# Performance work log

Measured on AMD Instinct MI355X. Metric: run time of the kernel, lower is better.

The kernel has to match this reference:

```python
import jax, jax.numpy as jnp
from jax import lax

D_MODEL = 1024
BATCH = 2
SEQ = 8192
DEPTH = 4

HEAD_DIM = 128
N_Q_HEADS = 8
N_KV_HEADS = 2
Q_PER_KV = N_Q_HEADS // N_KV_HEADS
ATTN_WIDTH = N_Q_HEADS * HEAD_DIM
KV_WIDTH = N_KV_HEADS * HEAD_DIM
WINDOW = 128
BLOCK = 128
ROPE_THETA = 10000.0

D_RNN = D_MODEL
N_RNN_BLOCKS = 8
RNN_BLOCK_W = D_RNN // N_RNN_BLOCKS
CONV_W = 4
LRU_C = 8.0

N_IN = ATTN_WIDTH + 2 * KV_WIDTH + 2 * D_RNN + 2 * D_MODEL
SPLITS = [ATTN_WIDTH,
          ATTN_WIDTH + KV_WIDTH,
          ATTN_WIDTH + 2 * KV_WIDTH,
          ATTN_WIDTH + 2 * KV_WIDTH + D_RNN,
          ATTN_WIDTH + 2 * KV_WIDTH + 2 * D_RNN,
          ATTN_WIDTH + 2 * KV_WIDTH + 2 * D_RNN + D_MODEL]

N_GROUPS = 4
EXPERTS_PER_GROUP = 8
N_EXPERTS = N_GROUPS * EXPERTS_PER_GROUP
TOP_K = 2
D_EXPERT = 512
MOE_BLOCK = 128

ALPHA = (2 * DEPTH) ** 0.25
BETA = (8 * DEPTH) ** -0.25
LN_EPS = 1e-5


def layer_norm(x, g, b):
    xf = x.astype(jnp.float32)
    mu = xf.mean(-1, keepdims=True)
    var = jnp.square(xf - mu).mean(-1, keepdims=True)
    y = (xf - mu) * lax.rsqrt(var + LN_EPS) * g.astype(jnp.float32) + b.astype(jnp.float32)
    return y.astype(x.dtype)


def rope(t):
    S = t.shape[1]
    inv = ROPE_THETA ** (-jnp.arange(0, HEAD_DIM, 2, dtype=jnp.float32) / HEAD_DIM)
    ang = jnp.arange(S, dtype=jnp.float32)[:, None] * inv[None, :]
    cos = jnp.cos(ang)[None, :, None, :]
    sin = jnp.sin(ang)[None, :, None, :]
    tf = t.astype(jnp.float32)
    t1, t2 = tf[..., : HEAD_DIM // 2], tf[..., HEAD_DIM // 2:]
    return jnp.concatenate([t1 * cos - t2 * sin, t2 * cos + t1 * sin], axis=-1).astype(t.dtype)


def window_attention(q, k, v, sink):
    B, S = q.shape[0], q.shape[1]
    nb = S // BLOCK
    qb = q.reshape(B, nb, BLOCK, N_KV_HEADS, Q_PER_KV, HEAD_DIM)

    def neighbours(t):
        tp = jnp.pad(t, ((0, 0), (BLOCK, BLOCK), (0, 0), (0, 0)))
        tp = tp.reshape(B, nb + 2, BLOCK, N_KV_HEADS, HEAD_DIM)
        return jnp.concatenate([tp[:, :-2], tp[:, 1:-1], tp[:, 2:]], axis=2)

    kw, vw = neighbours(k), neighbours(v)
    s = jnp.einsum('bnqhgd,bnkhd->bnhgqk', qb, kw,
                   preferred_element_type=jnp.float32) * (HEAD_DIM ** -0.5)
    qi = jnp.arange(BLOCK)[:, None]
    kj = jnp.arange(3 * BLOCK)[None, :]
    rel = kj - BLOCK - qi
    kpos = jnp.arange(nb)[:, None, None] * BLOCK + kj[None] - BLOCK
    mask = (jnp.abs(rel) <= WINDOW)[None] & (kpos >= 0) & (kpos < S)
    s = jnp.where(mask[None, :, None, None], s, -1e30)
    sk = sink.astype(jnp.float32).reshape(1, 1, N_KV_HEADS, Q_PER_KV, 1, 1)
    m = jnp.maximum(s.max(-1, keepdims=True), sk)
    p = jnp.exp(s - m)
    denom = p.sum(-1, keepdims=True) + jnp.exp(sk - m)
    p = (p / denom).astype(v.dtype)
    o = jnp.einsum('bnhgqk,bnkhd->bnqhgd', p, vw)
    return o.reshape(B, S, ATTN_WIDTH)


def centred_conv(x, w, b):
    S = x.shape[1]
    left = CONV_W // 2
    xp = jnp.pad(x, ((0, 0), (left, CONV_W - 1 - left), (0, 0)))
    y = xp[:, 0:S] * w[0]
    for tap in range(1, CONV_W):
        y = y + xp[:, tap:tap + S] * w[tap]
    return y + b


def block_diag(x, w, b):
    B, S = x.shape[0], x.shape[1]
    y = jnp.einsum('bsnc,ncd->bsnd', x.reshape(B, S, N_RNN_BLOCKS, RNN_BLOCK_W), w)
    return y.reshape(B, S, D_RNN) + b


def linear_scan(a, u):
    def comb(left, right):
        a1, b1 = left
        a2, b2 = right
        return a1 * a2, a2 * b1 + b2
    _, h = lax.associative_scan(comb, (a, u), axis=1)
    return h


def rg_lru(xc, w_r, b_r, w_i, b_i, lam, reverse):
    r = jax.nn.sigmoid(block_diag(xc, w_r, b_r).astype(jnp.float32))
    i = jax.nn.sigmoid(block_diag(xc, w_i, b_i).astype(jnp.float32))
    log_a = -LRU_C * r * jax.nn.softplus(-lam.astype(jnp.float32))
    a = jnp.exp(log_a)
    mult = jnp.sqrt(-jnp.expm1(2.0 * log_a))
    u = xc.astype(jnp.float32) * i * mult
    if reverse:
        h = jnp.flip(linear_scan(jnp.flip(a, 1), jnp.flip(u, 1)), 1)
    else:
        h = linear_scan(a, u)
    return h


def mixer(x, w_in, w_sink, w_conv, b_conv, w_rec_gate, b_rec_gate, w_in_gate, b_in_gate,
          lru_lambda, w_attn_o, w_rnn_o, w_out):
    B, S = x.shape[0], x.shape[1]
    z = x @ w_in
    q, k, v, xr, yr, ga, gr = jnp.split(z, SPLITS, axis=-1)
    q = rope(q.reshape(B, S, N_Q_HEADS, HEAD_DIM))
    k = rope(k.reshape(B, S, N_KV_HEADS, HEAD_DIM))
    v = v.reshape(B, S, N_KV_HEADS, HEAD_DIM)
    y_attn = window_attention(q, k, v, w_sink) @ w_attn_o

    xc = centred_conv(xr, w_conv, b_conv)
    h = (rg_lru(xc, w_rec_gate[0], b_rec_gate[0], w_in_gate[0], b_in_gate[0], lru_lambda[0], False)
         + rg_lru(xc, w_rec_gate[1], b_rec_gate[1], w_in_gate[1], b_in_gate[1], lru_lambda[1], True))
    y_rnn = (h.astype(x.dtype) * jax.nn.gelu(yr, approximate=True)) @ w_rnn_o

    merged = jax.nn.sigmoid(ga) * y_attn + jax.nn.sigmoid(gr) * y_rnn
    return merged @ w_out


def hier_moe(x, w_rg, b_rg, w_re, b_re, w_g, w_u, w_d):
    B, S, D = x.shape
    T = B * S
    xt = x.reshape(T, D)
    g_prob = jax.nn.softmax((xt @ w_rg + b_rg).astype(jnp.float32), axis=-1)
    g_val, g_idx = lax.top_k(g_prob, 1)
    e_logits = (xt @ w_re + b_re).astype(jnp.float32).reshape(T, N_GROUPS, EXPERTS_PER_GROUP)
    e_in_group = jnp.take_along_axis(e_logits, g_idx[:, :, None], axis=1)[:, 0]
    top_l, top_i = lax.top_k(e_in_group, TOP_K)
    gate = jax.nn.softmax(top_l, axis=-1) * g_val

    eid = (g_idx * EXPERTS_PER_GROUP + top_i).reshape(-1)
    tok = jnp.repeat(jnp.arange(T, dtype=jnp.int32), TOP_K)
    wt = gate.reshape(-1).astype(x.dtype)
    n_assign = T * TOP_K
    order = jnp.argsort(eid)
    se = eid[order]
    counts = jnp.bincount(eid, length=N_EXPERTS)
    starts = jnp.cumsum(counts) - counts
    pcounts = (counts + MOE_BLOCK - 1) // MOE_BLOCK * MOE_BLOCK
    pends = jnp.cumsum(pcounts)
    pstarts = pends - pcounts
    dest = pstarts[se] + jnp.arange(n_assign, dtype=jnp.int32) - starts[se]
    n_blocks = -(-n_assign // MOE_BLOCK) + N_EXPERTS
    n_rows = n_blocks * MOE_BLOCK
    buf_tok = jnp.full((n_rows,), T, jnp.int32).at[dest].set(tok[order])
    buf_w = jnp.zeros((n_rows,), x.dtype).at[dest].set(wt[order])
    block_e = jnp.minimum(jnp.searchsorted(pends, jnp.arange(n_blocks) * MOE_BLOCK, side='right'),
                          N_EXPERTS - 1)
    x_pad = jnp.concatenate([xt, jnp.zeros((1, D), xt.dtype)], axis=0)
    xb = x_pad[buf_tok].reshape(n_blocks, MOE_BLOCK, D)

    def expert_block(args):
        xblk, e = args
        hid = jax.nn.silu(xblk @ w_g[e]) * (xblk @ w_u[e])
        return hid @ w_d[e]

    yb = lax.map(expert_block, (xb, block_e)).reshape(n_rows, D) * buf_w[:, None]
    out = jnp.zeros((T + 1, D), x.dtype).at[buf_tok].add(yb)[:T]
    return out.reshape(B, S, D)


def setup_inputs(seed: int = 0) -> dict:
    key = jax.random.key(seed)
    ks = jax.random.split(key, 24)
    f32 = jnp.float32

    def nrm(k, shape, scale):
        return jax.random.normal(k, shape, f32) * scale

    x = nrm(ks[0], (BATCH, SEQ, D_MODEL), 1.0)
    col_scale = jnp.concatenate([jnp.ones((ATTN_WIDTH + KV_WIDTH,), f32),
                                 jnp.full((KV_WIDTH,), BETA, f32),
                                 jnp.ones((2 * D_RNN + 2 * D_MODEL,), f32)])
    w_in = nrm(ks[1], (DEPTH, D_MODEL, N_IN), D_MODEL ** -0.5) * col_scale
    w_sink = nrm(ks[2], (DEPTH, N_Q_HEADS), 0.5)
    w_conv = nrm(ks[3], (DEPTH, CONV_W, D_RNN), CONV_W ** -0.5)
    b_conv = nrm(ks[4], (DEPTH, D_RNN), 0.02)
    w_rec_gate = nrm(ks[5], (DEPTH, 2, N_RNN_BLOCKS, RNN_BLOCK_W, RNN_BLOCK_W), RNN_BLOCK_W ** -0.5)
    b_rec_gate = nrm(ks[6], (DEPTH, 2, D_RNN), 0.02)
    w_in_gate = nrm(ks[7], (DEPTH, 2, N_RNN_BLOCKS, RNN_BLOCK_W, RNN_BLOCK_W), RNN_BLOCK_W ** -0.5)
    b_in_gate = nrm(ks[8], (DEPTH, 2, D_RNN), 0.02)
    u = jax.random.uniform(ks[9], (DEPTH, 2, D_RNN), f32, 0.9, 0.999)
    s = u ** (1.0 / LRU_C)
    lru_lambda = jnp.log(s) - jnp.log1p(-s)
    w_attn_o = nrm(ks[10], (DEPTH, ATTN_WIDTH, D_MODEL), ATTN_WIDTH ** -0.5 * BETA)
    w_rnn_o = nrm(ks[11], (DEPTH, D_RNN, D_MODEL), D_RNN ** -0.5 * BETA)
    w_out = nrm(ks[12], (DEPTH, D_MODEL, D_MODEL), D_MODEL ** -0.5 * BETA)
    ln_g = 1.0 + nrm(ks[13], (DEPTH, 2, D_MODEL), 0.02)
    ln_b = nrm(ks[14], (DEPTH, 2, D_MODEL), 0.02)
    w_router_group = nrm(ks[15], (DEPTH, D_MODEL, N_GROUPS), D_MODEL ** -0.5)
    b_router_group = nrm(ks[16], (DEPTH, N_GROUPS), 0.01)
    w_router_expert = nrm(ks[17], (DEPTH, D_MODEL, N_EXPERTS), D_MODEL ** -0.5)
    b_router_expert = nrm(ks[18], (DEPTH, N_EXPERTS), 0.01)
    w_exp_gate = nrm(ks[19], (DEPTH, N_EXPERTS, D_MODEL, D_EXPERT), D_MODEL ** -0.5)
    w_exp_up = nrm(ks[20], (DEPTH, N_EXPERTS, D_MODEL, D_EXPERT), D_MODEL ** -0.5 * BETA)
    w_exp_down = nrm(ks[21], (DEPTH, N_EXPERTS, D_EXPERT, D_MODEL), D_EXPERT ** -0.5 * BETA)
    return {"x": x, "w_in": w_in, "w_sink": w_sink, "w_conv": w_conv, "b_conv": b_conv,
            "w_rec_gate": w_rec_gate, "b_rec_gate": b_rec_gate,
            "w_in_gate": w_in_gate, "b_in_gate": b_in_gate, "lru_lambda": lru_lambda,
            "w_attn_o": w_attn_o, "w_rnn_o": w_rnn_o, "w_out": w_out,
            "ln_g": ln_g, "ln_b": ln_b,
            "w_router_group": w_router_group, "b_router_group": b_router_group,
            "w_router_expert": w_router_expert, "b_router_expert": b_router_expert,
            "w_exp_gate": w_exp_gate, "w_exp_up": w_exp_up, "w_exp_down": w_exp_down}


def reference(x, w_in, w_sink, w_conv, b_conv, w_rec_gate, b_rec_gate, w_in_gate, b_in_gate,
              lru_lambda, w_attn_o, w_rnn_o, w_out, ln_g, ln_b,
              w_router_group, b_router_group, w_router_expert, b_router_expert,
              w_exp_gate, w_exp_up, w_exp_down):
    for l in range(DEPTH):
        mix = mixer(x, w_in[l], w_sink[l], w_conv[l], b_conv[l], w_rec_gate[l], b_rec_gate[l],
                    w_in_gate[l], b_in_gate[l], lru_lambda[l], w_attn_o[l], w_rnn_o[l], w_out[l])
        x = layer_norm(ALPHA * x + mix, ln_g[l, 0], ln_b[l, 0])
        ffn = hier_moe(x, w_router_group[l], b_router_group[l], w_router_expert[l], b_router_expert[l],
                       w_exp_gate[l], w_exp_up[l], w_exp_down[l])
        x = layer_norm(ALPHA * x + ffn, ln_g[l, 1], ln_b[l, 1])
    return x
```

## Files before the change

kernel.hip:

```cpp
#include <hip/hip_runtime.h>
#include <hip/hip_bf16.h>
#include <cstdio>
#include <cstdint>

#ifndef MK_ONE_LAUNCH
#define MK_ONE_LAUNCH 1
#endif
#ifndef EN_ATTN
#define EN_ATTN 1
#endif
#ifndef EN_RNN
#define EN_RNN 1
#endif
#ifndef EN_MOE
#define EN_MOE 1
#endif

constexpr int DM = 1024, NBATCH = 2, SEQ = 8192, TOK = NBATCH * SEQ, DEPTH = 4;
constexpr int HD = 128, NQH = 8, NKVH = 2, KVW = NKVH * HD, WIN = 128;
constexpr int NIN = 5632;
constexpr int NEXP = 32, DEXP = 512, MOE_ROWS_MAX = 40960, MOE_TILES_MAX = 160;
constexpr float ALPHA = 1.6817928305074292f;
constexpr float LN_EPS = 1e-5f;
constexpr int CHUNK = 128, NCHUNK = SEQ / CHUNK;
// ... 540 lines not shown

constexpr int LDS_BYTES = 147456;

#define GAS __attribute__((address_space(1)))
#define LAS __attribute__((address_space(3)))
typedef unsigned short bf16raw;
typedef unsigned v4u __attribute__((ext_vector_type(4)));
typedef unsigned v2u __attribute__((ext_vector_type(2)));
typedef float f32x4 __attribute__((ext_vector_type(4)));
typedef float f32x2 __attribute__((ext_vector_type(2)));
typedef short bf16x8 __attribute__((ext_vector_type(8)));
#define LDS_WAIT() asm volatile("s_waitcnt lgkmcnt(0)" ::: "memory")
__device__ __forceinline__ unsigned f2bf(float f) { unsigned u = __builtin_bit_cast(unsigned, f); return (u + 0x7fffu + ((u >> 16) & 1u)) >> 16; }
__device__ __forceinline__ unsigned pk2(float lo, float hi) { return f2bf(lo) | (f2bf(hi) << 16); }
__device__ __forceinline__ float bflo(unsigned w) { return __builtin_bit_cast(float, w << 16); }
__device__ __forceinline__ float bfhi(unsigned w) { return __builtin_bit_cast(float, w & 0xffff0000u); }
__device__ __forceinline__ float wave_sum(float v) {
#pragma unroll
    for (int o = 1; o < 64; o <<= 1) v += __shfl_xor(v, o);
    return v;
}

#define XB_TMO      128
#define XB_XCNT(j)  (256  + 64 * (j))
#define XB_XSUB(j)  (1280 + 64 * (j))
#define XB_XGEN(j)  (2304 + 64 * (j))
#define XB_TOP      3328
#define XB_TOPGEN   3392
#define XCD_BAR_WORDS 3456
#define XB_SPIN_CAP (1u << 18)

__device__ __forceinline__ unsigned xb_ld(unsigned* p)              { return __hip_atomic_load(p, __ATOMIC_RELAXED, __HIP_MEMORY_SCOPE_AGENT); }
__device__ __forceinline__ unsigned xb_add(unsigned* p, unsigned v) { return __hip_atomic_fetch_add(p, v, __ATOMIC_RELAXED, __HIP_MEMORY_SCOPE_AGENT); }
__device__ __forceinline__ unsigned xb_xcc_id() { return (unsigned)__builtin_amdgcn_s_getreg((3 << 11) | 20) & 0xFu; }
#define XB_SPIN(cond, bar) do { unsigned _sp = 0; while (cond) { __builtin_amdgcn_s_sleep(1); \
    if ((++_sp & 255u) == 0u) { if (xb_ld(&(bar)[XB_TMO])) break; if (_sp > XB_SPIN_CAP) { atomicAdd(&(bar)[XB_TMO], 1u); break; } } } } while (0)

struct XcdBarrier {
    unsigned* bar; unsigned x;
    volatile LAS unsigned* st;
};

__device__ __forceinline__ XcdBarrier xcd_barrier_post(unsigned* bar, volatile LAS unsigned* st) {
    XcdBarrier b; b.bar = bar; b.x = xb_xcc_id(); b.st = st;
    if (threadIdx.x == 0) (void)xb_add(&bar[XB_XCNT(b.x)], 1u);
    return b;
}
__device__ __forceinline__ void xcd_barrier_complete(unsigned* bar, unsigned x, unsigned& nloc, unsigned& nx) {
    const unsigned G = gridDim.x * gridDim.y * gridDim.z;
    unsigned sum, cnt, mine, sp = 0u;
    for (;;) {
        sum = 0u; cnt = 0u; mine = 0u;
#pragma unroll
        for (unsigned j = 0; j < 16; ++j) { const unsigned c = xb_ld(&bar[XB_XCNT(j)]); sum += c; cnt += (c > 0u) ? 1u : 0u; mine = (j == x) ? c : mine; }
        if (sum == G) break;
        __builtin_amdgcn_s_sleep(1);
        if ((++sp & 255u) == 0u) { if (xb_ld(&bar[XB_TMO])) break; if (sp > XB_SPIN_CAP) { atomicAdd(&bar[XB_TMO], 1u); break; } }
    }
    nloc = mine > 0u ? mine : 1u; nx = cnt > 0u ? cnt : 1u;
}

__device__ __forceinline__ void xcd_barrier(const XcdBarrier& b) {
    asm volatile("s_waitcnt vmcnt(0)" ::: "memory");
    __syncthreads();
    if (threadIdx.x == 0) {
        unsigned* bar = b.bar;
        __builtin_amdgcn_s_waitcnt(0);
        unsigned nloc = b.st[0], nx = b.st[1];
        if (nloc == 0u) { xcd_barrier_complete(bar, b.x, nloc, nx); b.st[0] = nloc; b.st[1] = nx; }
        const unsigned old = xb_add(&bar[XB_XSUB(b.x)], 1u);
        const unsigned gen = old / nloc;
        if (old + 1u == (gen + 1u) * nloc) {
            __builtin_amdgcn_fence(__ATOMIC_RELEASE, "agent");
            asm volatile("s_waitcnt vmcnt(0)" ::: "memory");
            const unsigned og = xb_add(&bar[XB_TOP], 1u);
            const unsigned tg = og / nx;
            if (og + 1u == (tg + 1u) * nx) xb_add(&bar[XB_TOPGEN], 1u);
            else XB_SPIN(xb_ld(&bar[XB_TOPGEN]) == tg, bar);
            __builtin_amdgcn_fence(__ATOMIC_ACQUIRE, "agent");
            xb_add(&bar[XB_XGEN(b.x)], 1u);
            asm volatile("s_waitcnt vmcnt(0)" ::: "memory");
        } else {
            XB_SPIN(xb_ld(&bar[XB_XGEN(b.x)]) == gen, bar);
            __builtin_amdgcn_fence(__ATOMIC_ACQUIRE, "agent");
            asm volatile("s_waitcnt vmcnt(0)" ::: "memory");
        }
    }
    __syncthreads();
}
template <int MAP> __device__ __forceinline__ int dest_row(int n, int aux) {
    if (MAP == 1) { if (n >= 1280) return n; const int hb = n & ~127, d = n & 127, dd = d & 63; return hb + 32 * (dd >> 4) + 8 * ((dd >> 2) & 3) + 4 * (d >> 6) + (dd & 3); }
    if (MAP == 2) return 256 * (n >> 7) + 128 * aux + (n & 127);
    return n;
}
template <int MAP> __device__ __forceinline__ void p0_transpose_item(const float* W, int K, int N, bf16raw* WT, int aux, LAS float* scr, int item, int lane) {
    const int nblk = N / 32, kb = item / nblk, nb = item % nblk, k0 = 64 * kb, n0 = 32 * nb;
    float t[32];
#pragma unroll
    for (int i = 0; i < 32; ++i) { const int kk = 2 * i + (lane >> 5); t[i] = __builtin_nontemporal_load(W + (size_t)(k0 + kk) * N + n0 + (lane & 31)); }
#pragma unroll
    for (int i = 0; i < 32; ++i) { const int kk = 2 * i + (lane >> 5); scr[kk * 33 + (lane & 31)] = t[i]; }
    LDS_WAIT(); asm volatile("" ::: "memory");
    const int c = lane & 7;
#pragma unroll
    for (int j = 0; j < 4; ++j) { const int n = (lane >> 3) + 8 * j; const LAS float* s = scr + (8 * c) * 33 + n;
        v4u o; o.x = pk2(s[0 * 33], s[1 * 33]); o.y = pk2(s[2 * 33], s[3 * 33]); o.z = pk2(s[4 * 33], s[5 * 33]); o.w = pk2(s[6 * 33], s[7 * 33]);
        *(v4u*)(WT + (size_t)dest_row<MAP>(n0 + n, aux) * K + k0 + 8 * c) = o; }
    LDS_WAIT(); asm volatile("" ::: "memory");
}
struct Ptrs {
    const float* in[22]; float* out; unsigned char* ws;
};
__device__ __forceinline__ void p0_prologue(const Ptrs& P, LAS unsigned char* lds, int vcu, int G, int wave, int lane) {
    LAS float* scr = (LAS float*)(lds + wave * 16384);
    const int gw = vcu * NWAVES + wave, NGW = G * NWAVES;
    bf16raw* WIN = (bf16raw*)(P.ws + WS_WIN); bf16raw* WAO = (bf16raw*)(P.ws + WS_WAO); bf16raw* WRO = (bf16raw*)(P.ws + WS_WRO); bf16raw* WOUT = (bf16raw*)(P.ws + WS_WOUT);
    bf16raw* WG = (bf16raw*)(P.ws + WS_WG); bf16raw* WGU = (bf16raw*)(P.ws + WS_WGU); bf16raw* WD = (bf16raw*)(P.ws + WS_WD);
    constexpr int I_IN = 16 * (NIN / 32);
    constexpr int I_SQ = 16 * 32;
    constexpr int I_G = 2 * 4;
    constexpr int I_E = 16 * 16;
    constexpr int N_IN = DEPTH * I_IN, N_SQ = DEPTH * I_SQ, N_G = DEPTH * 16 * I_G, N_E = DEPTH * NEXP * I_E;
    constexpr int NITEMS = N_IN + 3 * N_SQ + 2 * N_G + 3 * N_E;
    for (int it = gw; it < NITEMS; it += NGW) {
        int r = it;
        if (r < N_IN) { const int l = r / I_IN; p0_transpose_item<1>(P.in[1] + (size_t)l * DM * NIN, DM, NIN, WIN + (size_t)l * NIN * DM, 0, scr, r % I_IN, lane); continue; } r -= N_IN;
        if (r < N_SQ) { const int l = r / I_SQ; p0_transpose_item<0>(P.in[10] + (size_t)l * DM * DM, DM, DM, WAO + (size_t)l * DM * DM, 0, scr, r % I_SQ, lane); continue; } r -= N_SQ;
        if (r < N_SQ) { const int l = r / I_SQ; p0_transpose_item<0>(P.in[11] + (size_t)l * DM * DM, DM, DM, WRO + (size_t)l * DM * DM, 0, scr, r % I_SQ, lane); continue; } r -= N_SQ;
        if (r < N_SQ) { const int l = r / I_SQ; p0_transpose_item<0>(P.in[12] + (size_t)l * DM * DM, DM, DM, WOUT + (size_t)l * DM * DM, 0, scr, r % I_SQ, lane); continue; } r -= N_SQ;
        if (r < 2 * N_G) { const int gate = r / N_G; r -= gate * N_G; const int mat = r / I_G;
            const int l = mat >> 4, dir = (mat >> 3) & 1, n = mat & 7;
            p0_transpose_item<0>(P.in[gate ? 7 : 5] + (size_t)mat * 16384, 128, 128, WG + ((size_t)((l * 2 + dir) * 2 + gate) * 8 + n) * 16384, 0, scr, r % I_G, lane); continue; } r -= 2 * N_G;
        if (r < 2 * N_E) { const int s = r / N_E; r -= s * N_E; const int le = r / I_E;
            p0_transpose_item<2>(P.in[s ? 20 : 19] + (size_t)le * DM * DEXP, DM, DEXP, WGU + (size_t)le * 1024 * DM, s, scr, r % I_E, lane); continue; } r -= 2 * N_E;
        { const int le = r / I_E; p0_transpose_item<0>(P.in[21] + (size_t)le * DEXP * DM, DEXP, DM, WD + (size_t)le * DM * DEXP, 0, scr, r % I_E, lane); }
    }
    const int gt = gw * 64 + lane, NGT = NGW * 64;
    float* rc = (float*)(P.ws + WS_RCOS); float* rs = (float*)(P.ws + WS_RSIN);
    for (int i = gt; i < SEQ * 64; i += NGT) { const int t = i >> 6, f = i & 63;
        const float inv = (float)pow(10000.0, -(double)f / 64.0); const float ang = (float)t * inv;
        rc[i] = (float)cos((double)ang); rs[i] = (float)sin((double)ang); }
    float* sp = (float*)(P.ws + WS_SP);
    for (int i = gt; i < DEPTH * 2 * 1024; i += NGT) { const double lam = (double)P.in[9][i]; sp[i] = (float)(8.0 * log1p(exp(-lam))); }
    float* wr = (float*)(P.ws + WS_WR);
    for (int i = gt; i < DEPTH * 36 * 1024; i += NGT) { const int l = i / (36 * 1024), o = (i / 1024) % 36, k = i & 1023;
        wr[i] = o < 4 ? P.in[15][((size_t)l * 1024 + k) * 4 + o] : P.in[17][((size_t)l * 1024 + k) * 32 + (o - 4)]; }
    bf16raw* XB = (bf16raw*)(P.ws + WS_XB);
    for (int i = gt; i < TOK * DM / 8; i += NGT) { const f32x4 a = *(const f32x4*)(P.in[0] + (size_t)i * 8), b = *(const f32x4*)(P.in[0] + (size_t)i * 8 + 4);
        v4u o; o.x = pk2(a[0], a[1]); o.y = pk2(a[2], a[3]); o.z = pk2(b[0], b[1]); o.w = pk2(b[2], b[3]); *(v4u*)(XB + (size_t)i * 8) = o; }
}

constexpr int XC_LD = 272;
constexpr int SCAN_XC = 0, SCAN_OUT = 128 * XC_LD, OUT_LD = 528;
__device__ __forceinline__ float one_minus_exp(float x) {
    float p = 1.f + x * (1.f / 7.f); p = 1.f + x * (1.f / 6.f) * p; p = 1.f + x * 0.2f * p; p = 1.f + x * 0.25f * p; p = 1.f + x * (1.f / 3.f) * p; p = 1.f + x * 0.5f * p;
    const float small = -x * p, big = 1.f - __builtin_amdgcn_exp2f(1.4426950408889634f * x);
    return x > -0.3f ? small : big;
}
typedef float f32x4s __attribute__((ext_vector_type(4)));
template <bool PASS2>
__device__ __forceinline__ void scan_unit(const Ptrs& P, LAS unsigned char* lds, int l, int b, int ch, int n, int tid, int wave, int lane) {
    const bf16raw* XR = (const bf16raw*)(P.ws + WS_XR);
    const int t0 = ch * CHUNK;
    {
        const int cg = tid & 15, tl = tid >> 4, c0 = n * 128 + cg * 8;
        float xv[7][8];
#pragma unroll
        for (int i = 0; i < 7; ++i) { const int t = t0 + 4 * tl - 2 + i;
            v4u raw = {0u, 0u, 0u, 0u};
            if (t >= 0 && t < SEQ) raw = *(const v4u*)(XR + ((size_t)(b * SEQ + t)) * 1024 + c0);
            xv[i][0] = bflo(raw.x); xv[i][1] = bfhi(raw.x); xv[i][2] = bflo(raw.y); xv[i][3] = bfhi(raw.y); xv[i][4] = bflo(raw.z); xv[i][5] = bfhi(raw.z); xv[i][6] = bflo(raw.w); xv[i][7] = bfhi(raw.w); }
        const float* wc = P.in[3] + (size_t)l * 4 * 1024 + c0; const float* bc = P.in[4] + (size_t)l * 1024 + c0;
        float w[4][8], bb[8];
#pragma unroll
        for (int tap = 0; tap < 4; ++tap) { const f32x4 a = *(const f32x4*)(wc + tap * 1024), c = *(const f32x4*)(wc + tap * 1024 + 4);
            w[tap][0] = a[0]; w[tap][1] = a[1]; w[tap][2] = a[2]; w[tap][3] = a[3]; w[tap][4] = c[0]; w[tap][5] = c[1]; w[tap][6] = c[2]; w[tap][7] = c[3]; }
        { const f32x4 a = *(const f32x4*)bc, c = *(const f32x4*)(bc + 4); bb[0] = a[0]; bb[1] = a[1]; bb[2] = a[2]; bb[3] = a[3]; bb[4] = c[0]; bb[5] = c[1]; bb[6] = c[2]; bb[7] = c[3]; }
#pragma unroll
        for (int j = 0; j < 4; ++j) { float o[8];
#pragma unroll
            for (int e = 0; e < 8; ++e) o[e] = bb[e] + w[0][e] * xv[j][e] + w[1][e] * xv[j + 1][e] + w[2][e] * xv[j + 2][e] + w[3][e] * xv[j + 3][e];
            v4u pk; pk.x = pk2(o[0], o[1]); pk.y = pk2(o[2], o[3]); pk.z = pk2(o[4], o[5]); pk.w = pk2(o[6], o[7]);
            *(LAS v4u*)(lds + SCAN_XC + (4 * tl + j) * XC_LD + cg * 16) = pk; }
    }
    __syncthreads();
    const int col = lane & 15, q = lane >> 4, dcol = 16 * wave + col, gc = n * 128 + dcol;
    const bf16raw* WG = (const bf16raw*)(P.ws + WS_WG);
    bf16x8 Bf[2][2][4];
    float br[2], bi[2], spv[2];
#pragma unroll
    for (int dir = 0; dir < 2; ++dir) {
#pragma unroll
        for (int gate = 0; gate < 2; ++gate)
#pragma unroll
            for (int ks = 0; ks < 4; ++ks) Bf[dir][gate][ks] = *(const bf16x8*)(WG + (((size_t)((l * 2 + dir) * 2 + gate) * 8 + n) * 128 + dcol) * 128 + 32 * ks + 8 * q);
        br[dir] = P.in[6][(size_t)(l * 2 + dir) * 1024 + gc]; bi[dir] = P.in[8][(size_t)(l * 2 + dir) * 1024 + gc]; spv[dir] = ((const float*)(P.ws + WS_SP))[(size_t)(l * 2 + dir) * 1024 + gc];
    }
    f32x2* SUMM = (f32x2*)(P.ws + WS_SUMM);
#pragma unroll
    for (int dir = 0; dir < 2; ++dir) {
        float carry = 0.f, atot = 1.f;
        if (PASS2) {
            const int nlist = dir == 0 ? ch : (NCHUNK - 1 - ch);
            const int lo = (q * nlist) >> 2, hi = ((q + 1) * nlist) >> 2;
            float A = 1.f, H = 0.f;
            for (int i = lo; i < hi; ++i) { const int c2 = dir == 0 ? i : (NCHUNK - 1 - i);
                const f32x2 s = SUMM[((size_t)((b * 2 + dir) * NCHUNK + c2)) * 1024 + gc]; H = s.x * H + s.y; A = A * s.x; }
#pragma unroll
            for (int k = 0; k < 4; ++k) { const float Ak = __shfl(A, col + 16 * k), Hk = __shfl(H, col + 16 * k); carry = Ak * carry + Hk; }
        }
#pragma unroll 1
        for (int kk = 0; kk < 8; ++kk) {
            const int kb = dir == 0 ? kk : 7 - kk;
            f32x4s accr = {0.f, 0.f, 0.f, 0.f}, acci = {0.f, 0.f, 0.f, 0.f};
#pragma unroll
            for (int ks = 0; ks < 4; ++ks) { const bf16x8 a = *(const LAS bf16x8*)(lds + SCAN_XC + (16 * kb + col) * XC_LD + (32 * ks + 8 * q) * 2);
                accr = __builtin_amdgcn_mfma_f32_16x16x32_bf16(a, Bf[dir][0][ks], accr, 0, 0, 0);
                acci = __builtin_amdgcn_mfma_f32_16x16x32_bf16(a, Bf[dir][1][ks], acci, 0, 0, 0); }
            float av[4], uv[4];
#pragma unroll
            for (int j = 0; j < 4; ++j) {
                const unsigned short xraw = *(const LAS unsigned short*)(lds + SCAN_XC + (16 * kb + 4 * q + j) * XC_LD + dcol * 2);
                const float xc = __builtin_bit_cast(float, (unsigned)xraw << 16);
                const float r = pg8::sigmoid_f(accr[j] + br[dir]), ig = pg8::sigmoid_f(acci[j] + bi[dir]);
                const float la = -r * spv[dir];
                av[j] = __builtin_amdgcn_exp2f(1.4426950408889634f * la);
                uv[j] = xc * ig * __builtin_amdgcn_sqrtf(one_minus_exp(2.f * la));
            }
            float Pc[4], Sc[4];
            if (dir == 0) { Pc[0] = av[0]; Sc[0] = uv[0];
#pragma unroll
                for (int j = 1; j < 4; ++j) { Pc[j] = Pc[j - 1] * av[j]; Sc[j] = av[j] * Sc[j - 1] + uv[j]; } }
            else { Pc[3] = av[3]; Sc[3] = uv[3];
#pragma unroll
                for (int j = 2; j >= 0; --j) { Pc[j] = Pc[j + 1] * av[j]; Sc[j] = av[j] * Sc[j + 1] + uv[j]; } }
            const float Pa = dir == 0 ? Pc[3] : Pc[0], Sa = dir == 0 ? Sc[3] : Sc[0];
            float hs = carry, run = carry;
#pragma unroll
            for (int k = 0; k < 4; ++k) { const int qq = dir == 0 ? k : 3 - k;
                const float Ak = __shfl(Pa, col + 16 * qq), Hk = __shfl(Sa, col + 16 * qq);
                if (qq == q) hs = run;
                run = Ak * run + Hk; atot *= Ak; }
            carry = run;
            if (PASS2) {
#pragma unroll
                for (int j = 0; j < 4; ++j) { const float h = Sc[j] + Pc[j] * hs;
                    LAS float* op = (LAS float*)(lds + SCAN_OUT + (16 * kb + 4 * q + j) * OUT_LD + dcol * 4);
                    if (dir == 0) *op = h; else *op = *op + h; }
            }
        }
        if (!PASS2) { if (q == 0) SUMM[((size_t)((b * 2 + dir) * NCHUNK + ch)) * 1024 + gc] = (f32x2){atot, carry}; }
    }
    if (PASS2) {
        __syncthreads();
        const bf16raw* YG = (const bf16raw*)(P.ws + WS_YG); bf16raw* HG = (bf16raw*)(P.ws + WS_HG);
        const int cg = tid & 15, tl = tid >> 4, c0 = n * 128 + cg * 8;
#pragma unroll
        for (int j = 0; j < 4; ++j) { const int t = t0 + 4 * tl + j; const size_t go = ((size_t)(b * SEQ + t)) * 1024 + c0;
            const f32x4 h0 = *(const LAS f32x4*)(lds + SCAN_OUT + (4 * tl + j) * OUT_LD + cg * 32), h1 = *(const LAS f32x4*)(lds + SCAN_OUT + (4 * tl + j) * OUT_LD + cg * 32 + 16); const v4u yv = *(const v4u*)(YG + go);
            v4u o; o.x = pk2(h0[0] * bflo(yv.x), h0[1] * bfhi(yv.x)); o.y = pk2(h0[2] * bflo(yv.y), h0[3] * bfhi(yv.y));
            o.z = pk2(h1[0] * bflo(yv.z), h1[1] * bfhi(yv.z)); o.w = pk2(h1[2] * bflo(yv.w), h1[3] * bfhi(yv.w));
            *(v4u*)(HG + go) = o; }
    }
    __syncthreads();
}

__device__ __forceinline__ void ln1_router_phase(const Ptrs& P, LAS unsigned char* lds, int l, int vcu, int G, int tid, int wave, int lane) {
    float* X1 = (float*)(P.ws + WS_X1); bf16raw* XB = (bf16raw*)(P.ws + WS_XB);
    const float* gam = P.in[13] + (size_t)(l * 2 + 0) * 1024; const float* bet = P.in[14] + (size_t)(l * 2 + 0) * 1024;
    const float* WR = (const float*)(P.ws + WS_WR) + (size_t)l * 36 * 1024;
    LAS int* lcnt = (LAS int*)lds;
    if (tid < NEXP) lcnt[tid] = 0;
    __syncthreads();
    int* tok_e = (int*)(P.ws + WS_ROUTE + RT_TOKE); int* tok_pos = (int*)(P.ws + WS_ROUTE + RT_TOKPOS); float* tok_w = (float*)(P.ws + WS_ROUTE + RT_TOKW);
    f32x4 gv[4], bv[4];
#pragma unroll
    for (int j = 0; j < 4; ++j) { gv[j] = *(const f32x4*)(gam + 4 * lane + 256 * j); bv[j] = *(const f32x4*)(bet + 4 * lane + 256 * j); }
    const float mybias = lane < 4 ? P.in[16][l * 4 + lane] : (lane < 36 ? P.in[18][l * 32 + lane - 4] : 0.f);
    for (int it = 0; it < 2; ++it) { const int m0 = vcu * 64 + wave * 8 + it * 4;
        f32x4 x[4][4]; float lg[4];
#pragma unroll
        for (int r = 0; r < 4; ++r) {
            float* row = X1 + (size_t)(m0 + r) * 1024; float s = 0.f;
#pragma unroll
            for (int j = 0; j < 4; ++j) { x[r][j] = *(const f32x4*)(row + 4 * lane + 256 * j); s += (x[r][j][0] + x[r][j][1]) + (x[r][j][2] + x[r][j][3]); }
            const float mean = wave_sum(s) * (1.f / 1024.f); float s2 = 0.f;
#pragma unroll
            for (int j = 0; j < 4; ++j) { x[r][j] = x[r][j] - mean; s2 += (x[r][j][0] * x[r][j][0] + x[r][j][1] * x[r][j][1]) + (x[r][j][2] * x[r][j][2] + x[r][j][3] * x[r][j][3]); }
            const float rstd = 1.f / sqrtf(wave_sum(s2) * (1.f / 1024.f) + LN_EPS);
#pragma unroll
            for (int j = 0; j < 4; ++j) { x[r][j] = x[r][j] * rstd * gv[j] + bv[j];
                *(f32x4*)(row + 4 * lane + 256 * j) = x[r][j];
                v2u o; o.x = pk2(x[r][j][0], x[r][j][1]); o.y = pk2(x[r][j][2], x[r][j][3]);
                *(v2u*)(XB + (size_t)(m0 + r) * 1024 + 4 * lane + 256 * j) = o; }
            lg[r] = 0.f;
        }
        for (int o = 0; o < 36; ++o) {
            f32x4 w[4];
#pragma unroll
            for (int j = 0; j < 4; ++j) w[j] = *(const f32x4*)(WR + (size_t)o * 1024 + 4 * lane + 256 * j);
#pragma unroll
            for (int r = 0; r < 4; ++r) { float p = 0.f;
#pragma unroll
                for (int j = 0; j < 4; ++j) p += (x[r][j][0] * w[j][0] + x[r][j][1] * w[j][1]) + (x[r][j][2] * w[j][2] + x[r][j][3] * w[j][3]);
                p = wave_sum(p); if (lane == o) lg[r] = p; }
        }
#pragma unroll
        for (int r = 0; r < 4; ++r) {
            const float v = lg[r] + mybias;
            float g[4];
#pragma unroll
            for (int k = 0; k < 4; ++k) g[k] = __shfl(v, k);
            int gi = 0; float gm = g[0];
#pragma unroll
            for (int k = 1; k < 4; ++k) if (g[k] > gm) { gm = g[k]; gi = k; }
            float den = 0.f;
#pragma unroll
            for (int k = 0; k < 4; ++k) den += expf(g[k] - gm);
            const float gval = 1.f / den;
            float e[8];
#pragma unroll
            for (int k = 0; k < 8; ++k) e[k] = __shfl(v, 4 + 8 * gi + k);
            int i1 = 0; float v1 = e[0];
#pragma unroll
            for (int k = 1; k < 8; ++k) if (e[k] > v1) { v1 = e[k]; i1 = k; }
            int i2 = -1; float v2 = 0.f;
#pragma unroll
            for (int k = 0; k < 8; ++k) if (k != i1 && (i2 < 0 || e[k] > v2)) { v2 = e[k]; i2 = k; }
            const float ex = expf(v2 - v1), w1 = gval / (1.f + ex), w2 = gval * ex / (1.f + ex);
            if (lane == 0) { const int m = m0 + r, e1 = gi * 8 + i1, e2 = gi * 8 + i2;
                const int p1 = __hip_atomic_fetch_add(lcnt + e1, 1, __ATOMIC_RELAXED, __HIP_MEMORY_SCOPE_WORKGROUP), p2 = __hip_atomic_fetch_add(lcnt + e2, 1, __ATOMIC_RELAXED, __HIP_MEMORY_SCOPE_WORKGROUP);
                tok_e[2 * m] = e1; tok_pos[2 * m] = p1; tok_w[2 * m] = w1; tok_e[2 * m + 1] = e2; tok_pos[2 * m + 1] = p2; tok_w[2 * m + 1] = w2; }
        }
    }
    __syncthreads();
    if (tid < NEXP) ((int*)(P.ws + WS_ROUTE + RT_BLKCNT))[vcu * NEXP + tid] = lcnt[tid];
    __syncthreads();
}
__device__ __forceinline__ void gather_phase(const Ptrs& P, LAS unsigned char* lds, int l, int vcu, int G, int tid, int wave, int lane) {
    LAS int* ps = (LAS int*)lds;
    const int* blkcnt = (const int*)(P.ws + WS_ROUTE + RT_BLKCNT);
    { const int e = tid & 31, part = tid >> 5; int tot = 0, pre = 0;
#pragma unroll
        for (int i = 0; i < 16; ++i) { const int b2 = part * 16 + i; const int c = blkcnt[b2 * NEXP + e]; tot += c; pre += b2 < vcu ? c : 0; }
        ps[256 + part * 32 + e] = tot; ps[768 + part * 32 + e] = pre; }
    __syncthreads();
    if (tid < NEXP) { int tot = 0, pre = 0;
#pragma unroll
        for (int p2 = 0; p2 < 16; ++p2) { tot += ps[256 + p2 * 32 + tid]; pre += ps[768 + p2 * 32 + tid]; }
        ps[64 + tid] = tot; ps[128 + tid] = pre; }
    __syncthreads();
    if (tid == 0) { int acc = 0; for (int e = 0; e < NEXP; ++e) { ps[e] = acc; acc += (ps[64 + e] + 255) & ~255; } ps[32] = acc; }
    __syncthreads();
    const int* tok_e = (const int*)(P.ws + WS_ROUTE + RT_TOKE); const int* tok_pos = (const int*)(P.ws + WS_ROUTE + RT_TOKPOS); const float* tok_w = (const float*)(P.ws + WS_ROUTE + RT_TOKW);
    int* slot = (int*)(P.ws + WS_ROUTE + RT_SLOT); float* roww = (float*)(P.ws + WS_ROUTE + RT_ROWW); int* tile_e = (int*)(P.ws + WS_ROUTE + RT_TILEE);
    const bf16raw* XB = (const bf16raw*)(P.ws + WS_XB); bf16raw* XS = (bf16raw*)(P.ws + WS_XS);
    for (int i = 0; i < 16; ++i) { const int a = vcu * 128 + wave * 16 + i;
        const int e = tok_e[a], dest = ps[e] + ps[128 + e] + tok_pos[a];
        const v4u* src = (const v4u*)(XB + (size_t)(a >> 1) * 1024); v4u* dst = (v4u*)(XS + (size_t)dest * 1024);
        const v4u a0 = src[lane], a1 = src[64 + lane]; dst[lane] = a0; dst[64 + lane] = a1;
        if (lane == 0) { slot[dest] = a; roww[dest] = tok_w[a]; }
    }
    const int total = ps[32];
    for (int r = (vcu * NTHREADS + tid); r < total; r += G * NTHREADS) {
        int e = 0;
#pragma unroll 1
        for (int k = 1; k < NEXP; ++k) if (r >= ps[k]) e = k;
        if (r - ps[e] >= ps[64 + e]) { slot[r] = -1; roww[r] = 0.f; }
    }
    if (vcu == 0) {
        const int nt = total >> 8;
        for (int t = tid; t < nt; t += NTHREADS) { int e = 0;
#pragma unroll 1
            for (int k = 1; k < NEXP; ++k) if (t * 256 >= ps[k]) e = k;
            tile_e[t] = e; }
        if (tid == 0) tile_e[MOE_TILES_MAX] = nt;
    }
    __syncthreads();
}
__device__ __forceinline__ void ln2_phase(const Ptrs& P, int l, float* dstf, bool use_moe, int vcu, int G, int wave, int lane) {
    const float* X1 = (const float*)(P.ws + WS_X1); bf16raw* XB = (bf16raw*)(P.ws + WS_XB); const bf16raw* YB = (const bf16raw*)(P.ws + WS_YB);
    const float* gam = P.in[13] + (size_t)(l * 2 + 1) * 1024; const float* bet = P.in[14] + (size_t)(l * 2 + 1) * 1024;
    const int gw = vcu * NWAVES + wave, NGW = G * NWAVES;
    f32x4 gv[4], bv[4];
#pragma unroll
    for (int j = 0; j < 4; ++j) { gv[j] = *(const f32x4*)(gam + 4 * lane + 256 * j); bv[j] = *(const f32x4*)(bet + 4 * lane + 256 * j); }
    for (int m = gw; m < TOK; m += NGW) {
        f32x4 x[4]; float s = 0.f;
#pragma unroll
        for (int j = 0; j < 4; ++j) { x[j] = *(const f32x4*)(X1 + (size_t)m * 1024 + 4 * lane + 256 * j) * ALPHA;
            if (use_moe) { const v2u y0 = *(const v2u*)(YB + (size_t)(2 * m) * 1024 + 4 * lane + 256 * j), y1 = *(const v2u*)(YB + (size_t)(2 * m + 1) * 1024 + 4 * lane + 256 * j);
                x[j][0] += bflo(y0.x) + bflo(y1.x); x[j][1] += bfhi(y0.x) + bfhi(y1.x); x[j][2] += bflo(y0.y) + bflo(y1.y); x[j][3] += bfhi(y0.y) + bfhi(y1.y); }
            s += (x[j][0] + x[j][1]) + (x[j][2] + x[j][3]); }
        const float mean = wave_sum(s) * (1.f / 1024.f); float s2 = 0.f;
#pragma unroll
        for (int j = 0; j < 4; ++j) { x[j] = x[j] - mean; s2 += (x[j][0] * x[j][0] + x[j][1] * x[j][1]) + (x[j][2] * x[j][2] + x[j][3] * x[j][3]); }
        const float rstd = 1.f / sqrtf(wave_sum(s2) * (1.f / 1024.f) + LN_EPS);
#pragma unroll
        for (int j = 0; j < 4; ++j) { x[j] = x[j] * rstd * gv[j] + bv[j];
            *(f32x4*)(dstf + (size_t)m * 1024 + 4 * lane + 256 * j) = x[j];
            v2u o; o.x = pk2(x[j][0], x[j][1]); o.y = pk2(x[j][2], x[j][3]);
            *(v2u*)(XB + (size_t)m * 1024 + 4 * lane + 256 * j) = o; }
    }
}
// ... 167 lines not shown
```

Before: 4.059 ms.

## Batch RG-LRU scan sub-blocks and prefetch chunk summaries into registers

Restructures the bidirectional scan inner loop to process four 16-row sub-blocks per iteration, so the MFMA gate computations and cross-lane shuffles of several blocks can overlap instead of serialising on the carry. Chunk-summary loads for the second pass are issued up front as a fixed 16-entry register array, with padding entries set to the identity, rather than a data-dependent loop. It also reuses exp(la) to compute 1-a^2 instead of a second exp2, folds the log2e factor into the softplus constant, and clamps conv loads so they are unconditional. The cost is higher register pressure, which may reduce occupancy, and the fixed 16-entry bound assumes each lane's summary range never exceeds 16 chunks.

```diff
diff --git a/kernel.hip b/kernel.hip
--- a/kernel.hip
+++ b/kernel.hip
@@ -716,23 +716,35 @@
 
 constexpr int XC_LD = 272;
 constexpr int SCAN_XC = 0, SCAN_OUT = 128 * XC_LD, OUT_LD = 528;
-__device__ __forceinline__ float one_minus_exp(float x) {
+__device__ __forceinline__ float one_minus_a2(float x, float a) {
     float p = 1.f + x * (1.f / 7.f); p = 1.f + x * (1.f / 6.f) * p; p = 1.f + x * 0.2f * p; p = 1.f + x * 0.25f * p; p = 1.f + x * (1.f / 3.f) * p; p = 1.f + x * 0.5f * p;
-    const float small = -x * p, big = 1.f - __builtin_amdgcn_exp2f(1.4426950408889634f * x);
-    return x > -0.3f ? small : big;
+    return x > -0.3f ? -x * p : 1.f - a * a;
 }
 typedef float f32x4s __attribute__((ext_vector_type(4)));
 template <bool PASS2>
 __device__ __forceinline__ void scan_unit(const Ptrs& P, LAS unsigned char* lds, int l, int b, int ch, int n, int tid, int wave, int lane) {
     const bf16raw* XR = (const bf16raw*)(P.ws + WS_XR);
     const int t0 = ch * CHUNK;
+    const int col = lane & 15, q = lane >> 4, dcol = 16 * wave + col, gc = n * 128 + dcol;
+    const f32x2* SUMM = (const f32x2*)(P.ws + WS_SUMM);
+    f32x2 sm[2][16];
+    if (PASS2) {
+#pragma unroll
+        for (int dir = 0; dir < 2; ++dir) {
+            const int nlist = dir == 0 ? ch : (NCHUNK - 1 - ch), lo = (q * nlist) >> 2, hi = ((q + 1) * nlist) >> 2;
+#pragma unroll
+            for (int i = 0; i < 16; ++i) { const int idx = lo + i; const int ic = idx < NCHUNK ? idx : NCHUNK - 1; const int c2 = dir == 0 ? ic : (NCHUNK - 1 - ic);
+                const f32x2 s = SUMM[((size_t)((b * 2 + dir) * NCHUNK + c2)) * 1024 + gc];
+                sm[dir][i] = idx < hi ? s : (f32x2){1.f, 0.f}; }
+        }
+    }
     {
         const int cg = tid & 15, tl = tid >> 4, c0 = n * 128 + cg * 8;
         float xv[7][8];
 #pragma unroll
-        for (int i = 0; i < 7; ++i) { const int t = t0 + 4 * tl - 2 + i;
-            v4u raw = {0u, 0u, 0u, 0u};
-            if (t >= 0 && t < SEQ) raw = *(const v4u*)(XR + ((size_t)(b * SEQ + t)) * 1024 + c0);
+        for (int i = 0; i < 7; ++i) { const int t = t0 + 4 * tl - 2 + i; const int tc = t < 0 ? 0 : (t >= SEQ ? SEQ - 1 : t);
+            v4u raw = *(const v4u*)(XR + ((size_t)(b * SEQ + tc)) * 1024 + c0);
+            if (t != tc) raw = (v4u){0u, 0u, 0u, 0u};
             xv[i][0] = bflo(raw.x); xv[i][1] = bfhi(raw.x); xv[i][2] = bflo(raw.y); xv[i][3] = bfhi(raw.y); xv[i][4] = bflo(raw.z); xv[i][5] = bfhi(raw.z); xv[i][6] = bflo(raw.w); xv[i][7] = bfhi(raw.w); }
         const float* wc = P.in[3] + (size_t)l * 4 * 1024 + c0; const float* bc = P.in[4] + (size_t)l * 1024 + c0;
         float w[4][8], bb[8];
@@ -748,7 +760,6 @@
             *(LAS v4u*)(lds + SCAN_XC + (4 * tl + j) * XC_LD + cg * 16) = pk; }
     }
     __syncthreads();
-    const int col = lane & 15, q = lane >> 4, dcol = 16 * wave + col, gc = n * 128 + dcol;
     const bf16raw* WG = (const bf16raw*)(P.ws + WS_WG);
     bf16x8 Bf[2][2][4];
     float br[2], bi[2], spv[2];
@@ -758,62 +769,68 @@
         for (int gate = 0; gate < 2; ++gate)
 #pragma unroll
             for (int ks = 0; ks < 4; ++ks) Bf[dir][gate][ks] = *(const bf16x8*)(WG + (((size_t)((l * 2 + dir) * 2 + gate) * 8 + n) * 128 + dcol) * 128 + 32 * ks + 8 * q);
-        br[dir] = P.in[6][(size_t)(l * 2 + dir) * 1024 + gc]; bi[dir] = P.in[8][(size_t)(l * 2 + dir) * 1024 + gc]; spv[dir] = ((const float*)(P.ws + WS_SP))[(size_t)(l * 2 + dir) * 1024 + gc];
-    }
-    f32x2* SUMM = (f32x2*)(P.ws + WS_SUMM);
+        br[dir] = P.in[6][(size_t)(l * 2 + dir) * 1024 + gc]; bi[dir] = P.in[8][(size_t)(l * 2 + dir) * 1024 + gc]; spv[dir] = ((const float*)(P.ws + WS_SP))[(size_t)(l * 2 + dir) * 1024 + gc] * 1.4426950408889634f;
+    }
 #pragma unroll
     for (int dir = 0; dir < 2; ++dir) {
         float carry = 0.f, atot = 1.f;
         if (PASS2) {
-            const int nlist = dir == 0 ? ch : (NCHUNK - 1 - ch);
-            const int lo = (q * nlist) >> 2, hi = ((q + 1) * nlist) >> 2;
             float A = 1.f, H = 0.f;
-            for (int i = lo; i < hi; ++i) { const int c2 = dir == 0 ? i : (NCHUNK - 1 - i);
-                const f32x2 s = SUMM[((size_t)((b * 2 + dir) * NCHUNK + c2)) * 1024 + gc]; H = s.x * H + s.y; A = A * s.x; }
+#pragma unroll
+            for (int i = 0; i < 16; ++i) { H = sm[dir][i].x * H + sm[dir][i].y; A = A * sm[dir][i].x; }
 #pragma unroll
             for (int k = 0; k < 4; ++k) { const float Ak = __shfl(A, col + 16 * k), Hk = __shfl(H, col + 16 * k); carry = Ak * carry + Hk; }
         }
 #pragma unroll 1
-        for (int kk = 0; kk < 8; ++kk) {
-            const int kb = dir == 0 ? kk : 7 - kk;
-            f32x4s accr = {0.f, 0.f, 0.f, 0.f}, acci = {0.f, 0.f, 0.f, 0.f};
-#pragma unroll
-            for (int ks = 0; ks < 4; ++ks) { const bf16x8 a = *(const LAS bf16x8*)(lds + SCAN_XC + (16 * kb + col) * XC_LD + (32 * ks + 8 * q) * 2);
-                accr = __builtin_amdgcn_mfma_f32_16x16x32_bf16(a, Bf[dir][0][ks], accr, 0, 0, 0);
-                acci = __builtin_amdgcn_mfma_f32_16x16x32_bf16(a, Bf[dir][1][ks], acci, 0, 0, 0); }
-            float av[4], uv[4];
-#pragma unroll
-            for (int j = 0; j < 4; ++j) {
-                const unsigned short xraw = *(const LAS unsigned short*)(lds + SCAN_XC + (16 * kb + 4 * q + j) * XC_LD + dcol * 2);
-                const float xc = __builtin_bit_cast(float, (unsigned)xraw << 16);
-                const float r = pg8::sigmoid_f(accr[j] + br[dir]), ig = pg8::sigmoid_f(acci[j] + bi[dir]);
-                const float la = -r * spv[dir];
-                av[j] = __builtin_amdgcn_exp2f(1.4426950408889634f * la);
-                uv[j] = xc * ig * __builtin_amdgcn_sqrtf(one_minus_exp(2.f * la));
+        for (int half = 0; half < 2; ++half) {
+            float Pc[4][4], Sc[4][4], Pa[4], Sa[4];
+#pragma unroll
+            for (int i = 0; i < 4; ++i) {
+                const int kk = half * 4 + i, kb = dir == 0 ? kk : 7 - kk;
+                f32x4s accr = {0.f, 0.f, 0.f, 0.f}, acci = {0.f, 0.f, 0.f, 0.f};
+#pragma unroll
+                for (int ks = 0; ks < 4; ++ks) { const bf16x8 a = *(const LAS bf16x8*)(lds + SCAN_XC + (16 * kb + col) * XC_LD + (32 * ks + 8 * q) * 2);
+                    accr = __builtin_amdgcn_mfma_f32_16x16x32_bf16(a, Bf[dir][0][ks], accr, 0, 0, 0);
+                    acci = __builtin_amdgcn_mfma_f32_16x16x32_bf16(a, Bf[dir][1][ks], acci, 0, 0, 0); }
+                float av[4], uv[4];
+#pragma unroll
+                for (int j = 0; j < 4; ++j) {
+                    const unsigned short xraw = *(const LAS unsigned short*)(lds + SCAN_XC + (16 * kb + 4 * q + j) * XC_LD + dcol * 2);
+                    const float xc = __builtin_bit_cast(float, (unsigned)xraw << 16);
+                    const float r = pg8::sigmoid_f(accr[j] + br[dir]), ig = pg8::sigmoid_f(acci[j] + bi[dir]);
+                    const float la2 = -r * spv[dir];
+                    av[j] = __builtin_amdgcn_exp2f(la2);
+                    uv[j] = xc * ig * __builtin_amdgcn_sqrtf(one_minus_a2(la2 * 1.3862943611198906f, av[j]));
+                }
+                if (dir == 0) { Pc[i][0] = av[0]; Sc[i][0] = uv[0];
+#pragma unroll
+                    for (int j = 1; j < 4; ++j) { Pc[i][j] = Pc[i][j - 1] * av[j]; Sc[i][j] = av[j] * Sc[i][j - 1] + uv[j]; } }
+                else { Pc[i][3] = av[3]; Sc[i][3] = uv[3];
+#pragma unroll
+                    for (int j = 2; j >= 0; --j) { Pc[i][j] = Pc[i][j + 1] * av[j]; Sc[i][j] = av[j] * Sc[i][j + 1] + uv[j]; } }
+                Pa[i] = dir == 0 ? Pc[i][3] : Pc[i][0]; Sa[i] = dir == 0 ? Sc[i][3] : Sc[i][0];
             }
-            float Pc[4], Sc[4];
-            if (dir == 0) { Pc[0] = av[0]; Sc[0] = uv[0];
-#pragma unroll
-                for (int j = 1; j < 4; ++j) { Pc[j] = Pc[j - 1] * av[j]; Sc[j] = av[j] * Sc[j - 1] + uv[j]; } }
-            else { Pc[3] = av[3]; Sc[3] = uv[3];
-#pragma unroll
-                for (int j = 2; j >= 0; --j) { Pc[j] = Pc[j + 1] * av[j]; Sc[j] = av[j] * Sc[j + 1] + uv[j]; } }
-            const float Pa = dir == 0 ? Pc[3] : Pc[0], Sa = dir == 0 ? Sc[3] : Sc[0];
-            float hs = carry, run = carry;
-#pragma unroll
-            for (int k = 0; k < 4; ++k) { const int qq = dir == 0 ? k : 3 - k;
-                const float Ak = __shfl(Pa, col + 16 * qq), Hk = __shfl(Sa, col + 16 * qq);
-                if (qq == q) hs = run;
-                run = Ak * run + Hk; atot *= Ak; }
-            carry = run;
+            float Ak[4][4], Hk[4][4];
+#pragma unroll
+            for (int i = 0; i < 4; ++i)
+#pragma unroll
+                for (int k = 0; k < 4; ++k) { const int qq = dir == 0 ? k : 3 - k; Ak[i][k] = __shfl(Pa[i], col + 16 * qq); Hk[i][k] = __shfl(Sa[i], col + 16 * qq); }
+            float hs[4];
+#pragma unroll
+            for (int i = 0; i < 4; ++i) { float run = carry; hs[i] = carry;
+#pragma unroll
+                for (int k = 0; k < 4; ++k) { const int qq = dir == 0 ? k : 3 - k; if (qq == q) hs[i] = run; run = Ak[i][k] * run + Hk[i][k]; atot *= Ak[i][k]; }
+                carry = run; }
             if (PASS2) {
 #pragma unroll
-                for (int j = 0; j < 4; ++j) { const float h = Sc[j] + Pc[j] * hs;
-                    LAS float* op = (LAS float*)(lds + SCAN_OUT + (16 * kb + 4 * q + j) * OUT_LD + dcol * 4);
-                    if (dir == 0) *op = h; else *op = *op + h; }
+                for (int i = 0; i < 4; ++i) { const int kk = half * 4 + i, kb = dir == 0 ? kk : 7 - kk;
+#pragma unroll
+                    for (int j = 0; j < 4; ++j) { const float h = Sc[i][j] + Pc[i][j] * hs[i];
+                        LAS float* op = (LAS float*)(lds + SCAN_OUT + (16 * kb + 4 * q + j) * OUT_LD + dcol * 4);
+                        if (dir == 0) *op = h; else *op = *op + h; } }
             }
         }
-        if (!PASS2) { if (q == 0) SUMM[((size_t)((b * 2 + dir) * NCHUNK + ch)) * 1024 + gc] = (f32x2){atot, carry}; }
+        if (!PASS2) { if (q == 0) ((f32x2*)(P.ws + WS_SUMM))[((size_t)((b * 2 + dir) * NCHUNK + ch)) * 1024 + gc] = (f32x2){atot, carry}; }
     }
     if (PASS2) {
         __syncthreads();
```

Result: no change. 4.017 ms (-1.0%).
